# Optimization experiments

Hardware: AMD Instinct MI355X
Metric: run time of the kernel (lower is better)

## Reference

```python
"""Hybrid decoder trunk: 4 interleaved post-norm (DeepNorm) residual layers.

Layer i uses token mixer (i mod 2):
  0 -> DSA-style sparse attention: a lightweight token indexer scores every causal key,
       each query keeps the top-k keys (k = min(256, L/4)), gathers them and runs GQA softmax
       attention over the gathered keys only; partial rotary (first quarter of each head dim).
  1 -> GLA: gated linear attention with a low-rank data-dependent diagonal forget gate,
       chunked form (exact intra-chunk decay + recurrent inter-chunk state via lax.scan).
Every layer is followed by a dense squared-ReLU MLP. Each sub-layer:
  x <- LayerNorm(alpha * x + sublayer(x)),  alpha = (2*DEPTH)**0.25.

Inputs:  x (BATCH, SEQ, D_MODEL) float32, positions (BATCH, SEQ) int32, stacked per-layer weights.
Output:  (BATCH, SEQ, D_MODEL).
"""
import jax, jax.numpy as jnp
from jax import lax

D_MODEL = 1024
BATCH = 4
SEQ = 8192
DEPTH = 4

A_HEADS = 16
A_KV_HEADS = 4
A_HEAD_DIM = 64
A_REP = A_HEADS // A_KV_HEADS
IDX_HEADS = 8
IDX_DIM = 64
IDX_TOPK_MAX = 256
Q_BLOCK = 128
A_Q = A_HEADS * A_HEAD_DIM
A_KV = A_KV_HEADS * A_HEAD_DIM
A_IN = A_Q + 2 * A_KV + IDX_HEADS * IDX_DIM + IDX_DIM + IDX_HEADS
A_SPLITS = (A_Q, A_Q + A_KV, A_Q + 2 * A_KV, A_Q + 2 * A_KV + IDX_HEADS * IDX_DIM,
            A_Q + 2 * A_KV + IDX_HEADS * IDX_DIM + IDX_DIM)

B_HEADS = 4
B_DK = D_MODEL // 2 // B_HEADS
B_DV = D_MODEL // B_HEADS
B_GATE_RANK = 16
B_GATE_TAU = 16.0
B_CHUNK = 64
B_QK = B_HEADS * B_DK
B_V = B_HEADS * B_DV
B_IN = 2 * B_QK + 2 * B_V + B_GATE_RANK
B_SPLITS = (B_QK, 2 * B_QK, 2 * B_QK + B_V, 2 * B_QK + 2 * B_V)

D_FF = 4 * D_MODEL

ROPE_THETA = 500000.0
ROT_DIM = A_HEAD_DIM // 4
LN_EPS = 1e-5
RMS_EPS = 1e-6
DN_ALPHA = (2 * DEPTH) ** 0.25
DN_BETA = (8 * DEPTH) ** -0.25
N_A_LAYERS = (DEPTH + 1) // 2
N_B_LAYERS = DEPTH // 2


def layer_norm(x, g, b):
    xf = x.astype(jnp.float32)
    mu = jnp.mean(xf, axis=-1, keepdims=True)
    var = jnp.mean(jnp.square(xf - mu), axis=-1, keepdims=True)
    return ((xf - mu) * lax.rsqrt(var + LN_EPS) * g + b).astype(x.dtype)


def rotary_tables(positions):
    inv = ROPE_THETA ** (-jnp.arange(0, ROT_DIM, 2, dtype=jnp.float32) / ROT_DIM)
    ang = positions.astype(jnp.float32)[..., None] * inv
    return jnp.cos(ang), jnp.sin(ang)


def partial_rotary(t, cos, sin):
    half = cos.shape[-1]
    shape = cos.shape[:2] + (1,) * (t.ndim - 3) + (half,)
    c = cos.reshape(shape)
    s = sin.reshape(shape)
    t1 = t[..., :half].astype(jnp.float32)
    t2 = t[..., half:2 * half].astype(jnp.float32)
    return jnp.concatenate([(t1 * c - t2 * s).astype(t.dtype),
                            (t2 * c + t1 * s).astype(t.dtype),
                            t[..., 2 * half:]], axis=-1)


def dsa_mixer(x, cos, sin, w_in, w_o):
    bsz, L, _ = x.shape
    top_k = min(IDX_TOPK_MAX, L // 4)
    proj = x @ w_in
    q, k, v, iq, ik, iw = jnp.split(proj, A_SPLITS, axis=-1)
    q = partial_rotary(q.reshape(bsz, L, A_HEADS, A_HEAD_DIM), cos, sin)
    k = partial_rotary(k.reshape(bsz, L, A_KV_HEADS, A_HEAD_DIM), cos, sin)
    v = v.reshape(bsz, L, A_KV_HEADS, A_HEAD_DIM)
    iq = partial_rotary(iq.reshape(bsz, L, IDX_HEADS, IDX_DIM), cos, sin)
    ik = partial_rotary(ik, cos, sin)
    iw = iw.astype(jnp.float32) * IDX_HEADS ** -0.5
    key_idx = jnp.arange(L)

    def block(i):
        start = i * Q_BLOCK
        q_idx = start + jnp.arange(Q_BLOCK)
        iq_b = lax.dynamic_slice_in_dim(iq, start, Q_BLOCK, axis=1)
        iw_b = lax.dynamic_slice_in_dim(iw, start, Q_BLOCK, axis=1)
        s = jnp.einsum('bqhd,bsd->bqhs', iq_b, ik, preferred_element_type=jnp.float32) * IDX_DIM ** -0.5
        score = jnp.einsum('bqh,bqhs->bqs', iw_b, jax.nn.relu(s))
        causal = key_idx[None, :] <= q_idx[:, None]
        score = jnp.where(causal[None], score, -jnp.inf)
        _, sel = lax.top_k(score, top_k)
        valid = sel <= q_idx[None, :, None]
        k_sel = jax.vmap(lambda kk, ii: kk[ii])(k, sel)
        v_sel = jax.vmap(lambda vv, ii: vv[ii])(v, sel)
        q_b = lax.dynamic_slice_in_dim(q, start, Q_BLOCK, axis=1).reshape(bsz, Q_BLOCK, A_KV_HEADS, A_REP, A_HEAD_DIM)
        logits = jnp.einsum('bqgrd,bqkgd->bqgrk', q_b, k_sel, preferred_element_type=jnp.float32) * A_HEAD_DIM ** -0.5
        logits = jnp.where(valid[:, :, None, None, :], logits, -jnp.inf)
        p = jax.nn.softmax(logits, axis=-1)
        o = jnp.einsum('bqgrk,bqkgd->bqgrd', p.astype(v.dtype), v_sel)
        return o.reshape(bsz, Q_BLOCK, A_Q)

    out = lax.map(block, jnp.arange(L // Q_BLOCK))
    out = out.transpose(1, 0, 2, 3).reshape(bsz, L, A_Q)
    return out @ w_o


def gla_mixer(x, w_in, w_a2, b_a, g_norm, w_o):
    bsz, L, _ = x.shape
    n_c = L // B_CHUNK
    proj = x @ w_in
    q, k, v, r, a_low = jnp.split(proj, B_SPLITS, axis=-1)
    log_a = jax.nn.log_sigmoid((a_low @ w_a2 + b_a).astype(jnp.float32)) / B_GATE_TAU

    def to_chunks(t, d):
        return t.astype(jnp.float32).reshape(bsz, n_c, B_CHUNK, B_HEADS, d).transpose(1, 0, 3, 2, 4)

    qc = to_chunks(q, B_DK) * B_DK ** -0.5
    kc = to_chunks(k, B_DK)
    vc = to_chunks(v, B_DV)
    gc = to_chunks(log_a, B_DK)
    mask = jnp.tril(jnp.ones((B_CHUNK, B_CHUNK), dtype=bool))

    def step(state, inp):
        qi, ki, vi, gi = inp
        b = jnp.cumsum(gi, axis=2)
        b_last = b[:, :, -1:, :]
        diff = jnp.where(mask[None, None, :, :, None], b[:, :, :, None, :] - b[:, :, None, :, :], -jnp.inf)
        attn = jnp.einsum('bhid,bhjd,bhijd->bhij', qi, ki, jnp.exp(diff))
        intra = jnp.einsum('bhij,bhje->bhie', attn, vi)
        inter = jnp.einsum('bhid,bhde->bhie', qi * jnp.exp(b), state)
        new_state = jnp.exp(b_last)[:, :, 0, :, None] * state + jnp.einsum('bhjd,bhje->bhde', ki * jnp.exp(b_last - b), vi)
        return new_state, intra + inter

    state0 = jnp.zeros((bsz, B_HEADS, B_DK, B_DV), jnp.float32)
    _, outs = lax.scan(step, state0, (qc, kc, vc, gc))
    o = outs.transpose(1, 0, 3, 2, 4).reshape(bsz, L, B_HEADS, B_DV)
    o = o * lax.rsqrt(jnp.mean(jnp.square(o), axis=-1, keepdims=True) + RMS_EPS) * g_norm
    gate = jax.nn.silu(r.astype(jnp.float32).reshape(bsz, L, B_HEADS, B_DV))
    y = (o * gate).reshape(bsz, L, B_V).astype(x.dtype)
    return y @ w_o


def squared_relu_mlp(x, w_up, w_down):
    return jnp.square(jax.nn.relu(x @ w_up)) @ w_down


def setup_inputs(seed: int = 0) -> dict:
    key = jax.random.key(seed)
    ks = jax.random.split(key, 16)
    f32 = jnp.float32

    def nrm(k, shape, fan_in, scale=1.0):
        return jax.random.normal(k, shape, f32) * (scale * fan_in ** -0.5)

    x = jax.random.normal(ks[0], (BATCH, SEQ, D_MODEL), f32)
    positions = jnp.broadcast_to(jnp.arange(SEQ, dtype=jnp.int32), (BATCH, SEQ))
    a_w_in = nrm(ks[1], (N_A_LAYERS, D_MODEL, A_IN), D_MODEL)
    a_w_o = nrm(ks[2], (N_A_LAYERS, A_Q, D_MODEL), A_Q, DN_BETA)
    b_w_in = nrm(ks[3], (N_B_LAYERS, D_MODEL, B_IN), D_MODEL)
    b_w_a2 = nrm(ks[4], (N_B_LAYERS, B_GATE_RANK, B_QK), B_GATE_RANK)
    b_b_a = 0.1 * jax.random.normal(ks[5], (N_B_LAYERS, B_QK), f32)
    b_g_norm = 1.0 + 0.02 * jax.random.normal(ks[6], (N_B_LAYERS, B_DV), f32)
    b_w_o = nrm(ks[7], (N_B_LAYERS, B_V, D_MODEL), B_V, DN_BETA)
    ln_mix_g = 1.0 + 0.02 * jax.random.normal(ks[8], (DEPTH, D_MODEL), f32)
    ln_mix_b = 0.02 * jax.random.normal(ks[9], (DEPTH, D_MODEL), f32)
    mlp_w_up = nrm(ks[10], (DEPTH, D_MODEL, D_FF), D_MODEL)
    mlp_w_down = nrm(ks[11], (DEPTH, D_FF, D_MODEL), D_FF, DN_BETA)
    ln_mlp_g = 1.0 + 0.02 * jax.random.normal(ks[12], (DEPTH, D_MODEL), f32)
    ln_mlp_b = 0.02 * jax.random.normal(ks[13], (DEPTH, D_MODEL), f32)
    return {'x': x, 'positions': positions, 'a_w_in': a_w_in, 'a_w_o': a_w_o,
            'b_w_in': b_w_in, 'b_w_a2': b_w_a2, 'b_b_a': b_b_a, 'b_g_norm': b_g_norm, 'b_w_o': b_w_o,
            'ln_mix_g': ln_mix_g, 'ln_mix_b': ln_mix_b, 'mlp_w_up': mlp_w_up, 'mlp_w_down': mlp_w_down,
            'ln_mlp_g': ln_mlp_g, 'ln_mlp_b': ln_mlp_b}


def reference(x, positions, a_w_in, a_w_o, b_w_in, b_w_a2, b_b_a, b_g_norm, b_w_o,
              ln_mix_g, ln_mix_b, mlp_w_up, mlp_w_down, ln_mlp_g, ln_mlp_b):
    cos, sin = rotary_tables(positions)
    h = x
    for i in range(DEPTH):
        j = i // 2
        if i % 2 == 0:
            mix = dsa_mixer(h, cos, sin, a_w_in[j], a_w_o[j])
        else:
            mix = gla_mixer(h, b_w_in[j], b_w_a2[j], b_b_a[j], b_g_norm[j], b_w_o[j])
        h = layer_norm(DN_ALPHA * h + mix, ln_mix_g[i], ln_mix_b[i])
        h = layer_norm(DN_ALPHA * h + squared_relu_mlp(h, mlp_w_up[i], mlp_w_down[i]), ln_mlp_g[i], ln_mlp_b[i])
    return h
```

## Files before the change

### kernel.hip

```cpp
#include <hip/hip_runtime.h>
#include <hip/hip_cooperative_groups.h>
#include <cstdio>
#include <cstdint>
namespace cg = cooperative_groups;
namespace pg8 {
#define PG8_LAS __attribute__((address_space(3)))
typedef unsigned short bf16_t;
typedef short bf16x8 __attribute__((ext_vector_type(8)));
typedef float f32x4 __attribute__((ext_vector_type(4)));
typedef unsigned u32x4 __attribute__((ext_vector_type(4)));
constexpr int BM = 256, BK = 64, HALF = 128, HTB = HALF * BK * 2  , STAGE_BYTES = 8 * HTB, NXCD = 8, WGM = 8;

__host__ __device__ __forceinline__ int lds_byte(int r, int c) { const int st = (r >> 4) * 2 + (c >> 5), rr = r & 15, cc = c & 31, ob = rr * 64 + cc * 2; return st * 1024 + (ob ^ (((ob >> 9) & 1) << 5)); }
__host__ __device__ __forceinline__ void stage_rc(int b, int& R, int& C) { const int st = b / 1024, sb = b % 1024, swz = sb ^ (((sb >> 9) & 1) << 5); R = (st >> 1) * 16 + swz / 64; C = (st & 1) * 32 + (swz % 64) / 2; }
__host__ __device__ __forceinline__ int perm32(int rho) { const int n = rho >> 4, i = rho & 15; return 8 * (i >> 2) + 4 * n + (i & 3); }

struct Unit { int pm, pn; };
struct Gemm { const bf16_t* A; const bf16_t* Bt; int M, N, K, lda; };

struct StaticOrder {
    int nM, nN, nwg, G, c;
    __host__ __device__ void init(int M, int N, int G_, int c_) { nM = M / BM; nN = N / BM; nwg = nM * nN; G = G_; c = c_; }
    __host__ __device__ bool next(int i, Unit& u) const {
        const long L = (long)i * G + c; if (L >= nwg) return false;
// ... 322 lines not shown
      for (int i = 0; i < 8; ++i) qz[i] = 0; }
    const int qg = fr >> 2;
#define QF(st) ((((st) >> 1) == qg) ? (((st) & 1) ? qb : qa) : qz)
    const bf16_t* kbase = proj + (size_t)(b * SEQ) * AINP + 1024 + fq * 8;
    const int ntl = (nsel + 15) >> 4;
    f32x4 sacc[16];
#pragma unroll
    for (int jt = 0; jt < 16; ++jt) {
        f32x4 acc = (f32x4){0.f, 0.f, 0.f, 0.f};
        if (jt < ntl) { const int kidx = sl[jt * 16 + fr]; const bf16_t* kr = kbase + (size_t)kidx * AINP;
#pragma unroll
            for (int st = 0; st < 8; ++st) acc = MFMA16(*(const bf16x8*)(kr + st * 32), QF(st), acc); }
#pragma unroll
        for (int j = 0; j < 4; ++j) if (jt * 16 + 4 * fq + j >= nsel) acc[j] = -INFINITY;
        sacc[jt] = acc;
    }
#undef QF
    float mx = -INFINITY;
#pragma unroll
    for (int jt = 0; jt < 16; ++jt) mx = fmaxf(mx, fmaxf(fmaxf(sacc[jt][0], sacc[jt][1]), fmaxf(sacc[jt][2], sacc[jt][3])));
    mx = fmaxf(mx, __shfl_xor(mx, 16)); mx = fmaxf(mx, __shfl_xor(mx, 32));
    float sum = 0.f; bf16x8 pf[8];
#pragma unroll
    for (int s = 0; s < 8; ++s) { float p[8];
#pragma unroll
        for (int j = 0; j < 4; ++j) { p[j] = __builtin_amdgcn_exp2f((sacc[2 * s][j] - mx) * (0.125f * 1.4426950408889634f)); p[4 + j] = __builtin_amdgcn_exp2f((sacc[2 * s + 1][j] - mx) * (0.125f * 1.4426950408889634f)); }
        u32x4 pw; pw.x = pk2(p[0], p[1]); pw.y = pk2(p[2], p[3]); pw.z = pk2(p[4], p[5]); pw.w = pk2(p[6], p[7]);
        sum += ((p[0] + p[1]) + (p[2] + p[3])) + ((p[4] + p[5]) + (p[6] + p[7]));
        pf[s] = __builtin_bit_cast(bf16x8, pw); }
    sum += __shfl_xor(sum, 16); sum += __shfl_xor(sum, 32);
    const float inv = 1.f / sum;
    f32x4 oacc[16];
#pragma unroll
    for (int dt = 0; dt < 16; ++dt) oacc[dt] = (f32x4){0.f, 0.f, 0.f, 0.f};
    const bf16_t* vbase = proj + (size_t)(b * SEQ) * AINP + 1280 + (lane & 31) * 8;
    const unsigned traddr = (unsigned)(size_t)vimg + (unsigned)((8 * fq + ((lane >> 2) & 3)) * VROW + 8 * (lane & 3));
    u32x4 vld[16];
#define VGATHER(S) { _Pragma("unroll") for (int u = 0; u < 16; ++u) { const int rho = u * 2 + (lane >> 5); const int fqr = rho >> 3, j = rho & 7; \
        const int pos = (2 * (S) + (j >> 2)) * 16 + 4 * fqr + (j & 3); const int kidx = sl[pos]; vld[u] = *(const u32x4*)(vbase + (size_t)kidx * AINP); } }
    VGATHER(0)
#pragma unroll
    for (int s = 0; s < 8; ++s) {
        if (2 * s < ntl) {
#pragma unroll
            for (int u = 0; u < 16; ++u) { const int rho = u * 2 + (lane >> 5); *(LAS u32x4*)(vimg + rho * VROW + (lane & 31) * 16) = vld[u]; }
            if (s < 7) { if (2 * (s + 1) < ntl) VGATHER(s + 1) }
            LDS_WAIT();
            s16x4 t8[8];
#define PV4(T0) tr_read8<(T0) * 32>(traddr, t8); \
            oacc[T0] = MFMA16(pf[s], __builtin_shufflevector(t8[0], t8[1], 0, 1, 2, 3, 4, 5, 6, 7), oacc[T0]); \
            oacc[T0 + 1] = MFMA16(pf[s], __builtin_shufflevector(t8[2], t8[3], 0, 1, 2, 3, 4, 5, 6, 7), oacc[T0 + 1]); \
            oacc[T0 + 2] = MFMA16(pf[s], __builtin_shufflevector(t8[4], t8[5], 0, 1, 2, 3, 4, 5, 6, 7), oacc[T0 + 2]); \
            oacc[T0 + 3] = MFMA16(pf[s], __builtin_shufflevector(t8[6], t8[7], 0, 1, 2, 3, 4, 5, 6, 7), oacc[T0 + 3]);
            PV4(0) PV4(4) PV4(8) PV4(12)
#undef PV4
        }
    }
#undef VGATHER
    float ivj[4];
#pragma unroll
    for (int j = 0; j < 4; ++j) ivj[j] = __shfl(inv, 4 * fq + j);
#pragma unroll
    for (int dt = 0; dt < 16; ++dt) if (fq == (dt >> 2)) {
#pragma unroll
        for (int j = 0; j < 4; ++j) ao[(size_t)tok * DM + (4 * fq + j) * 64 + (dt & 3) * 16 + fr] = (bf16_t)f2bf(oacc[dt][j] * ivj[j]); }
}
#define CNT16(V, EXPR) ({ int c_ = 0; _Pragma("unroll") for (int i_ = 0; i_ < 16; ++i_) { const unsigned x_ = V[i_]; (void)x_; c_ += __popcll(__ballot(EXPR)); } c_; })
DI void dsa_phase(LAS unsigned char* lds, const bf16_t* proj, bf16_t* ao) {
    LAS unsigned* samp = (LAS unsigned*)(lds + D_SAMP); LAS unsigned* cval = (LAS unsigned*)(lds + D_CVAL); LAS unsigned short* cidx = (LAS unsigned short*)(lds + D_CIDX);
    LAS unsigned short* sel = (LAS unsigned short*)(lds + D_SEL); LAS unsigned* ctl = (LAS unsigned*)(lds + D_CTL);
    const int tid0 = my_tid(), wid = __builtin_amdgcn_readfirstlane(tid0 >> 6);
    const int bid0 = my_bid(), G0 = gridDim.x; const bool xmap = (G0 == 256);
    const int gfirst = xmap ? ((bid0 & 7) >> 1) * 1024 + (bid0 >> 3) + 32 * (bid0 & 1) : bid0, gstep = xmap ? 64 : G0, gend = xmap ? ((bid0 & 7) >> 1) * 1024 + 1024 : NTOK / 8;
    for (int g = gfirst; g < gend; g += gstep) {
        int lane = tid0 & 63; asm volatile("" : "+v"(lane));
        const int r = lane & 31, h = lane >> 5, tid = wid * 64 + lane;
        const int tok0 = g * 8, b = tok0 >> 13, s0 = tok0 & (SEQ - 1);
        const int ntile = (s0 + 8 + 31) >> 5;
        const bf16_t* kp0 = proj + (size_t)(b * SEQ + r) * AINP + 2048 + 8 * h;
        bf16x8 a0[4], a1[4]; float w0[4][4], w1[4][4];
        load_iq(proj, tok0, r, h, a0, w0); load_iq(proj, tok0 + 4, r, h, a1, w1);
        for (int st = wid; st < 32; st += 8) {
            const int kt = (st >> 1) * 16 + (st & 1); const int key = kt * 32 + r;
            unsigned u[4] = {0u, 0u, 0u, 0u};
            if (kt < ntile) { bf16x8 bb[4]; load_ik(kp0, kt, bb); float s4[4];
                score_tile(a0, bb, w0, s4); u[0] = sortable(h ? s4[2] : s4[0]); u[1] = sortable(h ? s4[3] : s4[1]);
                score_tile(a1, bb, w1, s4); u[2] = sortable(h ? s4[2] : s4[0]); u[3] = sortable(h ? s4[3] : s4[1]); }
#pragma unroll
            for (int e = 0; e < 4; ++e) { const int q = 4 * (e >> 1) + 2 * h + (e & 1); samp[q * 1024 + st * 32 + r] = (key > s0 + q) ? 0u : u[e]; }
        }
        __syncthreads();
        {   const int q = wid, n = s0 + q + 1; unsigned thr = 1u;
            if (n > 1024) { const int rem = n & 511; const int ns = 64 * (n >> 9) + (rem < 64 ? rem : 64); int rs = (448 * ns + n - 1) / n; rs = rs < 8 ? 8 : rs;
                unsigned sv[16];
#pragma unroll
                for (int i = 0; i < 16; ++i) sv[i] = samp[q * 1024 + lane + 64 * i];
                unsigned T = 0u;
                for (int bit = 31; bit >= 0; --bit) { const unsigned cand = T | (1u << bit); const int c = CNT16(sv, x_ >= cand); if (c >= rs) T = cand; }
                thr = T > 1u ? T : 1u; }
            if (lane == 0) { ctl[q] = thr; ctl[16 + q] = 0u; } }
        __syncthreads();
        {   unsigned th[4], cl[4] = {0u, 0u, 0u, 0u}, ch[4] = {0u, 0u, 0u, 0u};
#pragma unroll
            for (int e = 0; e < 4; ++e) th[e] = ctl[4 * (e >> 1) + 2 * h + (e & 1)];
            bf16x8 bb[4]; load_ik(kp0, wid < ntile ? wid : ntile - 1, bb);
            for (int kt = wid; kt < ntile; kt += 8) {
                bf16x8 nb[4]; load_ik(kp0, (kt + 8 < ntile) ? kt + 8 : ntile - 1, nb);
                const int key = kt * 32 + r; unsigned u[4]; float s4[4];
                score_tile(a0, bb, w0, s4); u[0] = sortable(h ? s4[2] : s4[0]); u[1] = sortable(h ? s4[3] : s4[1]);
                score_tile(a1, bb, w1, s4); u[2] = sortable(h ? s4[2] : s4[0]); u[3] = sortable(h ? s4[3] : s4[1]);
#pragma unroll
                for (int e = 0; e < 4; ++e) { const int q = 4 * (e >> 1) + 2 * h + (e & 1); const unsigned uu = (key > s0 + q) ? 0u : u[e];
                    const bool pass = uu >= th[e]; const unsigned long long m = __ballot(pass);
                    if (m) { const unsigned mlo = (unsigned)m, mhi = (unsigned)(m >> 32); const unsigned mh = h ? mhi : mlo, base = h ? ch[e] : cl[e];
                        if (pass) { const unsigned p = base + __popc(mh & ((1u << r) - 1u)); if (p < 128u) { const int ix = q * D_CAP + wid * 128 + (int)p; cval[ix] = uu; cidx[ix] = (unsigned short)key; } }
                        cl[e] += __popc(mlo); ch[e] += __popc(mhi); } }
#pragma unroll
                for (int ks = 0; ks < 4; ++ks) bb[ks] = nb[ks];
            }
            if (lane == 0) {
#pragma unroll
                for (int e = 0; e < 4; ++e) { ctl[24 + (4 * (e >> 1) + (e & 1)) * 8 + wid] = cl[e]; ctl[24 + (4 * (e >> 1) + 2 + (e & 1)) * 8 + wid] = ch[e]; } } }
        __syncthreads();
        int nsel = 0; bool fb = false;
        {   asm volatile("" : "+v"(lane)); const unsigned long long ltm = (1ull << lane) - 1ull;
            const int q = wid; LAS unsigned short* sl = sel + q * 256; const unsigned thr = ctl[q];
            unsigned cw[8], cnt = 0u; bool ovf = false;
#pragma unroll
            for (int w = 0; w < 8; ++w) { cw[w] = ctl[24 + q * 8 + w]; cnt += cw[w]; ovf = ovf || (cw[w] > 128u); }
            if (ovf || (thr > 1u && cnt < 256u)) { fb = true; if (lane == 0) ctl[16 + q] = 1u; }
            else { unsigned cv[16], ci[16];
#pragma unroll
                for (int i = 0; i < 16; ++i) { const unsigned o = (i & 1) * 64 + lane; const bool in = o < cw[i >> 1]; const int ix = q * D_CAP + (i >> 1) * 128 + (int)o;
                    cv[i] = in ? cval[ix] : 0u; ci[i] = in ? (unsigned)cidx[ix] : 0xffffu; }
                unsigned T = 0u, I = 0xffffu;
                if (cnt <= 256u) nsel = (int)cnt;
                else { nsel = 256;
                    for (int bit = 31; bit >= 0; --bit) { const unsigned cand = T | (1u << bit); const int c = CNT16(cv, x_ >= cand); if (c >= 256) T = cand; }
                    const int cgt = CNT16(cv, x_ > T), ceq = CNT16(cv, x_ == T), need = 256 - cgt;
                    if (ceq > need) { I = 0u;
                        for (int bit = 13; bit >= 0; --bit) { const unsigned cand = I | (1u << bit); int c = 0;
#pragma unroll
                            for (int i = 0; i < 16; ++i) c += __popcll(__ballot(cv[i] == T && ci[i] < cand));
                            if (c < need) I = cand; } } }
                int base = 0;
#pragma unroll
                for (int i = 0; i < 16; ++i) { const bool take = cv[i] > T || (cv[i] == T && ci[i] <= I && T != 0u); const unsigned long long mt = __ballot(take);
                    if (take) sl[base + __popcll(mt & ltm)] = (unsigned short)ci[i]; base += __popcll(mt); }
#pragma unroll
                for (int i = 0; i < 4; ++i) { const int p = lane + 64 * i; if (p >= nsel) sl[p] = (unsigned short)0; } }
            LDS_WAIT(); }
        __syncthreads();
        if (!fb) dsa_attend(proj, ao, tok0 + wid, b, nsel, sel + wid * 256, lds + wid * D_IMG, lane);
        __syncthreads();
        for (int q = 0; q < 8; ++q) {
            if (ctl[16 + q] == 0u) continue;
            LAS unsigned* row = (LAS unsigned*)lds; const int n = s0 + q + 1, ntq = (n + 31) >> 5, nround = (ntq * 32 + 255) & ~255;
            bf16x8 af[4]; float wf[4][4]; load_iq(proj, tok0 + (q & 4), r, h, af, wf);
            for (int kt = wid; kt < ntq; kt += 8) { bf16x8 bb[4]; load_ik(kp0, kt, bb); float s4[4];
                score_tile(af, bb, wf, s4);
                const int key = kt * 32 + r; const int ql = q & 3; const float sv = (ql == 0) ? s4[0] : (ql == 1) ? s4[1] : (ql == 2) ? s4[2] : s4[3];
                if (h == 0) row[key] = (key >= n) ? 0u : sortable(sv); }
            for (int i = ntq * 32 + tid; i < nround; i += 512) row[i] = 0u;
            __syncthreads();
            if (wid == 0) { full_select(row, nround, sel, lane); LDS_WAIT(); dsa_attend(proj, ao, tok0 + q, b, 256, sel, lds + D_FBIMG, lane); }
            __syncthreads();
        }
    }
}
constexpr int G_ALOW = 0, G_BC = 4096, G_TOT = 36864, G_KST = 38912, G_VT = 57344, G_QI = 94208, G_KI = 111616, G_AT = 129024, G_PART = 138240;
DI void gla_gate(LAS unsigned char* lds, const bf16_t* proj, const float* w_a2, const float* b_a, int t0, int hh, int tid) {
    LAS float* alow = (LAS float*)(lds + G_ALOW); LAS float* bc = (LAS float*)(lds + G_BC); LAS float* tot = (LAS float*)(lds + G_TOT);
    for (int i = tid; i < 1024; i += 512) alow[i] = bf1(proj[(size_t)(t0 + (i >> 4)) * BINP + 3072 + (i & 15)]);
    __syncthreads();
    const int d = tid & 127, jg = tid >> 7;
    float wv[16];
#pragma unroll
    for (int rr = 0; rr < 16; ++rr) wv[rr] = w_a2[rr * 512 + hh * 128 + d];
    const float bias = b_a[hh * 128 + d];
    float gl[16]; float run = 0.f;
#pragma unroll
    for (int jj = 0; jj < 16; ++jj) { const LAS f32x4* ap = (const LAS f32x4*)(alow + (jg * 16 + jj) * 16); float z = bias;
#pragma unroll
        for (int q4 = 0; q4 < 4; ++q4) { const f32x4 av = ap[q4]; z += av.x * wv[4 * q4] + av.y * wv[4 * q4 + 1] + av.z * wv[4 * q4 + 2] + av.w * wv[4 * q4 + 3]; }
        const float ls = fminf(z, 0.f) - __logf(1.f + __expf(-fabsf(z)));
        run += ls * 0.0625f; gl[jj] = run; }
    tot[jg * 128 + d] = run;
    __syncthreads();
    float off = 0.f;
#pragma unroll
    for (int q = 0; q < 3; ++q) if (q < jg) off += tot[q * 128 + d];
#pragma unroll
    for (int jj = 0; jj < 16; ++jj) bc[(jg * 16 + jj) * 128 + d] = off + gl[jj];
    __syncthreads();
}
DI void gla_load_vt(LAS unsigned char* lds, const bf16_t* proj, int t0, int hh, int tid) {
    LAS bf16_t* vt = (LAS bf16_t*)(lds + G_VT);
    for (int it = tid; it < 2048; it += 512) { const int j = it >> 5, e0 = (it & 31) * 8;
        const u32x4 vv = *(const u32x4*)(proj + (size_t)(t0 + j) * BINP + 1024 + hh * 256 + e0);
        vt[(e0 + 0) * 72 + j] = (bf16_t)(vv.x & 0xffffu); vt[(e0 + 1) * 72 + j] = (bf16_t)(vv.x >> 16); vt[(e0 + 2) * 72 + j] = (bf16_t)(vv.y & 0xffffu); vt[(e0 + 3) * 72 + j] = (bf16_t)(vv.y >> 16);
        vt[(e0 + 4) * 72 + j] = (bf16_t)(vv.z & 0xffffu); vt[(e0 + 5) * 72 + j] = (bf16_t)(vv.z >> 16); vt[(e0 + 6) * 72 + j] = (bf16_t)(vv.w & 0xffffu); vt[(e0 + 7) * 72 + j] = (bf16_t)(vv.w >> 16); }
}
DI void gla_g1(LAS unsigned char* lds, const bf16_t* proj, const float* w_a2, const float* b_a, bf16_t* DS, float* DEC) {
    const int tid = my_tid(), wid = tid >> 6, lane = tid & 63, r = lane & 31, h = lane >> 5;
    LAS float* bc = (LAS float*)(lds + G_BC); LAS bf16_t* kst = (LAS bf16_t*)(lds + G_KST); LAS bf16_t* vt = (LAS bf16_t*)(lds + G_VT);
    for (int unit = my_bid_v(); unit < 2048; unit += gridDim.x) {
        const int b = unit >> 9, hh = (unit >> 7) & 3, c = unit & 127, t0 = b * SEQ + c * 64;
        gla_gate(lds, proj, w_a2, b_a, t0, hh, tid);
        for (int it = tid; it < 1024; it += 512) { const int j = it >> 4, d0 = (it & 15) * 8;
            const u32x4 kv = *(const u32x4*)(proj + (size_t)(t0 + j) * BINP + 512 + hh * 128 + d0);
            const unsigned kw[4] = {kv.x, kv.y, kv.z, kv.w};
#pragma unroll
            for (int i = 0; i < 8; ++i) { const int d = d0 + i; const float kf = (i & 1) ? bfhi(kw[i >> 1]) : bflo(kw[i >> 1]);
                kst[d * 72 + j] = (bf16_t)f2bf(kf * __expf(bc[63 * 128 + d] - bc[j * 128 + d])); } }
        gla_load_vt(lds, proj, t0, hh, tid);
        if (tid < 128) DEC[(size_t)unit * 128 + tid] = __expf(bc[63 * 128 + tid]);
        __syncthreads();
        bf16x8 a[4];
#pragma unroll
        for (int ks = 0; ks < 4; ++ks) a[ks] = *(const LAS bf16x8*)(vt + (32 * wid + r) * 72 + ks * 16 + 8 * h);
#pragma unroll
        for (int nt = 0; nt < 4; ++nt) { f32x16 x;
#pragma unroll
            for (int i = 0; i < 16; ++i) x[i] = 0.f;
#pragma unroll
            for (int ks = 0; ks < 4; ++ks) x = MFMA32(a[ks], *(const LAS bf16x8*)(kst + (nt * 32 + r) * 72 + ks * 16 + 8 * h), x);
#pragma unroll
            for (int i = 0; i < 16; ++i) DS[((size_t)unit * 256 + 32 * wid + crow(i, h)) * 128 + nt * 32 + r] = (bf16_t)f2bf(x[i]); }
        __syncthreads();
    }
}
DI void gla_g2(bf16_t* DS, const float* DEC, int gtid, int gt) {
    for (int idx = gtid; idx < 131072; idx += gt) {
        const int bh = idx >> 13, e = (idx >> 5) & 255, d0 = (idx & 31) * 4;
        bf16_t* p = DS + ((size_t)(bh * 128) * 256 + e) * 128 + d0; const float* dp = DEC + (size_t)bh * 128 * 128 + d0;
        float S0 = 0.f, S1 = 0.f, S2 = 0.f, S3 = 0.f;
#pragma unroll 8
        for (int c = 0; c < 128; ++c) { const u32x2 v = *(const u32x2*)(p + (size_t)c * 32768); const f32x4 dc = *(const f32x4*)(dp + c * 128);
            u32x2 o; o.x = pk2(S0, S1); o.y = pk2(S2, S3); *(u32x2*)(p + (size_t)c * 32768) = o;
            S0 = dc.x * S0 + bflo(v.x); S1 = dc.y * S1 + bfhi(v.x); S2 = dc.z * S2 + bflo(v.y); S3 = dc.w * S3 + bfhi(v.y); }
    }
}
DI void gla_g3(LAS unsigned char* lds, bf16_t* proj, const float* w_a2, const float* b_a, const float* g_norm, const bf16_t* DS) {
    const int tid = my_tid(), wid = tid >> 6, lane = tid & 63, r = lane & 31, h = lane >> 5;
    LAS float* bc = (LAS float*)(lds + G_BC); LAS bf16_t* vt = (LAS bf16_t*)(lds + G_VT); LAS bf16_t* qi = (LAS bf16_t*)(lds + G_QI); LAS bf16_t* ki = (LAS bf16_t*)(lds + G_KI);
    LAS bf16_t* at = (LAS bf16_t*)(lds + G_AT); LAS float* part = (LAS float*)(lds + G_PART);
    for (int unit = my_bid_v(); unit < 2048; unit += gridDim.x) {
        const int b = unit >> 9, hh = (unit >> 7) & 3, c = unit & 127, t0 = b * SEQ + c * 64;
        gla_gate(lds, proj, w_a2, b_a, t0, hh, tid);
        for (int it = tid; it < 1024; it += 512) { const int j = it >> 4, d0 = (it & 15) * 8;
            const bf16_t* rp = proj + (size_t)(t0 + j) * BINP + hh * 128 + d0;
            const u32x4 qv = *(const u32x4*)rp, kv = *(const u32x4*)(rp + 512);
            const f32x4 b0 = *(const LAS f32x4*)(bc + j * 128 + d0), b1 = *(const LAS f32x4*)(bc + j * 128 + d0 + 4);
            const float bv[8] = {b0.x, b0.y, b0.z, b0.w, b1.x, b1.y, b1.z, b1.w};
            const unsigned qw[4] = {qv.x, qv.y, qv.z, qv.w}, kw[4] = {kv.x, kv.y, kv.z, kv.w};
            float qo[8], ko[8];
#pragma unroll
            for (int i = 0; i < 8; ++i) { const float qf = (i & 1) ? bfhi(qw[i >> 1]) : bflo(qw[i >> 1]), kf = (i & 1) ? bfhi(kw[i >> 1]) : bflo(kw[i >> 1]);
                qo[i] = qf * 0.08838834764831845f * __expf(bv[i]); ko[i] = kf * __expf(-bv[i]); }
            u32x4 qp, kp; qp.x = pk2(qo[0], qo[1]); qp.y = pk2(qo[2], qo[3]); qp.z = pk2(qo[4], qo[5]); qp.w = pk2(qo[6], qo[7]);
            kp.x = pk2(ko[0], ko[1]); kp.y = pk2(ko[2], ko[3]); kp.z = pk2(ko[4], ko[5]); kp.w = pk2(ko[6], ko[7]);
            *(LAS u32x4*)(qi + j * 136 + d0) = qp; *(LAS u32x4*)(ki + j * 136 + d0) = kp; }
        gla_load_vt(lds, proj, t0, hh, tid);
        __syncthreads();
        if (wid < 4) { const int it_ = wid >> 1, jt = wid & 1; f32x16 x;
#pragma unroll
            for (int i = 0; i < 16; ++i) x[i] = 0.f;
#pragma unroll
            for (int ks = 0; ks < 8; ++ks) x = MFMA32(*(const LAS bf16x8*)(qi + (it_ * 32 + r) * 136 + ks * 16 + 8 * h), *(const LAS bf16x8*)(ki + (jt * 32 + r) * 136 + ks * 16 + 8 * h), x);
#pragma unroll
            for (int i = 0; i < 16; ++i) { const int ii = it_ * 32 + crow(i, h), jj = jt * 32 + r; at[ii * 72 + jj] = (bf16_t)((jj <= ii) ? f2bf(x[i]) : 0u); } }
        __syncthreads();
        f32x16 o0, o1;
#pragma unroll
        for (int i = 0; i < 16; ++i) { o0[i] = 0.f; o1[i] = 0.f; }
#pragma unroll
        for (int ks = 0; ks < 4; ++ks) { const bf16x8 a = *(const LAS bf16x8*)(vt + (32 * wid + r) * 72 + ks * 16 + 8 * h);
            o0 = MFMA32(a, *(const LAS bf16x8*)(at + r * 72 + ks * 16 + 8 * h), o0); o1 = MFMA32(a, *(const LAS bf16x8*)(at + (32 + r) * 72 + ks * 16 + 8 * h), o1); }
        { const bf16_t* sp = DS + ((size_t)unit * 256 + 32 * wid + r) * 128 + 8 * h;
#pragma unroll
          for (int ks = 0; ks < 8; ++ks) { const bf16x8 a = *(const bf16x8*)(sp + ks * 16);
            o0 = MFMA32(a, *(const LAS bf16x8*)(qi + r * 136 + ks * 16 + 8 * h), o0); o1 = MFMA32(a, *(const LAS bf16x8*)(qi + (32 + r) * 136 + ks * 16 + 8 * h), o1); } }
        float ss0 = 0.f, ss1 = 0.f;
#pragma unroll
        for (int i = 0; i < 16; ++i) { ss0 += o0[i] * o0[i]; ss1 += o1[i] * o1[i]; }
        ss0 += __shfl_xor(ss0, 32); ss1 += __shfl_xor(ss1, 32);
        if (h == 0) { part[wid * 64 + r] = ss0; part[wid * 64 + 32 + r] = ss1; }
        __syncthreads();
        float t0s = 0.f, t1s = 0.f;
#pragma unroll
        for (int w = 0; w < 8; ++w) { t0s += part[w * 64 + r]; t1s += part[w * 64 + 32 + r]; }
        const float rs0 = 1.f / sqrtf(t0s * (1.f / 256.f) + 1e-6f), rs1 = 1.f / sqrtf(t1s * (1.f / 256.f) + 1e-6f);
#pragma unroll
        for (int gi = 0; gi < 4; ++gi) { const int e0 = 32 * wid + 8 * gi + 4 * h; const f32x4 gn = *(const f32x4*)(g_norm + e0);
#pragma unroll
            for (int nt = 0; nt < 2; ++nt) { bf16_t* yp = proj + (size_t)(t0 + nt * 32 + r) * BINP + 2048 + hh * 256 + e0; const u32x2 rv = *(const u32x2*)yp;
                const float rs = nt ? rs1 : rs0; const float rr[4] = {bflo(rv.x), bfhi(rv.x), bflo(rv.y), bfhi(rv.y)}; const float gv[4] = {gn.x, gn.y, gn.z, gn.w}; float y[4];
#pragma unroll
                for (int jj = 0; jj < 4; ++jj) { const float o = nt ? o1[4 * gi + jj] : o0[4 * gi + jj]; y[jj] = o * rs * gv[jj] * (rr[jj] / (1.f + __expf(-rr[jj]))); }
                u32x2 w2; w2.x = pk2(y[0], y[1]); w2.y = pk2(y[2], y[3]); *(u32x2*)yp = w2; } }
        __syncthreads();
    }
}
struct Args { const float* in[15]; float* out; unsigned char* ws; };
constexpr int CTX_OFF = LDS_BYTES - 256;
DI unsigned long long ctx_ld(LAS unsigned char* lds, int i) {
    volatile LAS unsigned* p = (volatile LAS unsigned*)(lds + CTX_OFF) + 2 * i; unsigned lo = p[0], hi = p[1];
    lo = __builtin_amdgcn_readfirstlane(lo); hi = __builtin_amdgcn_readfirstlane(hi); return ((unsigned long long)hi << 32) | lo;
}
#define CPTR(T, i) ((T)ctx_ld(lds, (i)))
#define GSYNC() cg::this_grid().sync()
__global__ void __launch_bounds__(512, 2) fwd(Args a) {
    extern __shared__ __attribute__((aligned(16))) unsigned char lds_raw[];
    LAS unsigned char* lds = (LAS unsigned char*)(unsigned)0u;
    if ((unsigned)(size_t)(LAS unsigned char*)lds_raw != 0u) return;
    if (threadIdx.x == 0) { LAS unsigned long long* c = (LAS unsigned long long*)(lds + CTX_OFF);
#pragma unroll
        for (int i = 0; i < 15; ++i) c[i] = (unsigned long long)a.in[i];
        c[15] = (unsigned long long)a.out; c[16] = (unsigned long long)a.ws; }
    __syncthreads();
    {
#ifndef NO_P0
            const int tid = my_tid(), lane = tid & 63, wid = __builtin_amdgcn_readfirstlane(tid >> 6), bid = my_bid(), G = gridDim.x;
            const int gw = bid * 8 + wid, ngw = G * 8, gtid = bid * 512 + tid, gt = G * 512;
            unsigned char* ws = CPTR(unsigned char*, 16);
            LAS float* scr = (LAS float*)(lds + wid * 16640);
            for (int j = 0; j < 2; ++j) {
                transpose_matrix(CPTR(const float*, 2) + (size_t)j * 1024 * AIN, 1024, AIN, AINP, (bf16_t*)(ws + OFF_AIN + j * SZ_AIN), scr, gw, ngw, lane);
                transpose_matrix(CPTR(const float*, 3) + (size_t)j * 1024 * 1024, 1024, 1024, 1024, (bf16_t*)(ws + OFF_AO + j * SZ_SQ), scr, gw, ngw, lane);
                transpose_matrix(CPTR(const float*, 4) + (size_t)j * 1024 * BIN, 1024, BIN, BINP, (bf16_t*)(ws + OFF_BIN + j * SZ_BIN), scr, gw, ngw, lane);
                transpose_matrix(CPTR(const float*, 8) + (size_t)j * 1024 * 1024, 1024, 1024, 1024, (bf16_t*)(ws + OFF_BO + j * SZ_SQ), scr, gw, ngw, lane); }
            for (int i = 0; i < 4; ++i) {
                transpose_matrix(CPTR(const float*, 11) + (size_t)i * 1024 * FF, 1024, FF, FF, (bf16_t*)(ws + OFF_UP + i * SZ_FF), scr, gw, ngw, lane);
                transpose_matrix(CPTR(const float*, 12) + (size_t)i * FF * 1024, FF, 1024, 1024, (bf16_t*)(ws + OFF_DN + i * SZ_FF), scr, gw, ngw, lane); }
            rot_table(CPTR(const int*, 1), (float*)(ws + WS_ROT), gtid, gt);
            const float* x = CPTR(const float*, 0); bf16_t* hb = (bf16_t*)(ws + WS_HB);
            for (size_t i = gtid; i < (size_t)NTOK * DM / 8; i += gt) { const f32x4 v0 = ((const f32x4*)x)[2 * i], v1 = ((const f32x4*)x)[2 * i + 1];
                u32x4 w; w.x = pk2(v0.x, v0.y); w.y = pk2(v0.z, v0.w); w.z = pk2(v1.x, v1.y); w.w = pk2(v1.z, v1.w); ((u32x4*)hb)[i] = w; }
#endif
    }
    GSYNC();
    enum { K_P0, K_GB, K_ROT, K_DSA, K_G1, K_G2, K_G3, K_GR, K_LN };
    int s = 0, k = 0;
    for (;;) {
        int kind, cnt;
        if (s & 1) { cnt = 3; kind = k == 0 ? K_GB : k == 1 ? K_GR : K_LN; }
        else if ((s & 2) == 0) { cnt = 5; kind = k == 0 ? K_GB : k == 1 ? K_ROT : k == 2 ? K_DSA : k == 3 ? K_GR : K_LN; }
        else { cnt = 6; kind = k == 0 ? K_GB : k == 1 ? K_G1 : k == 2 ? K_G2 : k == 3 ? K_G3 : k == 4 ? K_GR : K_LN; }
        if (kind == K_GB) {
            const int L = s >> 1, sub = s & 1, mix = L & 1, j = L >> 1;
            unsigned char* ws = CPTR(unsigned char*, 16);
            pg8::Gemm g; pg8::EpiBf16R E;
            g.A = (const bf16_t*)(ws + WS_HB); g.M = NTOK; g.K = 1024; g.lda = 1024; E.O = (bf16_t*)(ws + WS_R);
            if (sub == 0) { g.Bt = mix ? (const bf16_t*)(ws + OFF_BIN + j * SZ_BIN) : (const bf16_t*)(ws + OFF_AIN + j * SZ_AIN); g.N = mix ? BINP : AINP; E.act = 0; }
            else { g.Bt = (const bf16_t*)(ws + OFF_UP + L * SZ_FF); g.N = FF; E.act = 2; }
            E.ldc = g.N;
            pg8::StaticOrder S; S.init(NTOK, g.N, gridDim.x, (int)blockIdx.x);
#ifndef NO_GEMM
            pg8::gemm_phase<pg8::EpiBf16R, pg8::StaticOrder, true, true>(lds, g, S, E);
#endif
        } else if (kind == K_ROT) {
#ifndef NO_ROT
            const int tid = my_tid(), bid = my_bid(); unsigned char* ws = CPTR(unsigned char*, 16);
            rotary_phase((bf16_t*)(ws + WS_R), (const float*)(ws + WS_ROT), bid * 512 + tid, (int)gridDim.x * 512);
#endif
        } else if (kind == K_DSA) {
#ifndef NO_DSA
            unsigned char* ws = CPTR(unsigned char*, 16); dsa_phase(lds, (const bf16_t*)(ws + WS_R), (bf16_t*)(ws + WS_AO));
#endif
        } else if (kind == K_G1) {
#ifndef NO_G1
            const int j = s >> 2; unsigned char* ws = CPTR(unsigned char*, 16);
            gla_g1(lds, (const bf16_t*)(ws + WS_R), CPTR(const float*, 5) + (size_t)j * 16 * 512, CPTR(const float*, 6) + j * 512, (bf16_t*)(ws + WS_DS), (float*)(ws + WS_DEC));
#endif
        } else if (kind == K_G2) {
#ifndef NO_G2
            const int tid = my_tid(), bid = my_bid(); unsigned char* ws = CPTR(unsigned char*, 16);
            gla_g2((bf16_t*)(ws + WS_DS), (const float*)(ws + WS_DEC), bid * 512 + tid, (int)gridDim.x * 512);
#endif
        } else if (kind == K_G3) {
#ifndef NO_G3
            const int j = s >> 2; unsigned char* ws = CPTR(unsigned char*, 16);
            gla_g3(lds, (bf16_t*)(ws + WS_R), CPTR(const float*, 5) + (size_t)j * 16 * 512, CPTR(const float*, 6) + j * 512, CPTR(const float*, 7) + j * 256, (const bf16_t*)(ws + WS_DS));
#endif
        } else if (kind == K_GR) {
            const int L = s >> 1, sub = s & 1, mix = L & 1, j = L >> 1;
            unsigned char* ws = CPTR(unsigned char*, 16); float* out = CPTR(float*, 15);
            pg8::Gemm g; pg8::EpiResid E;
            g.M = NTOK; g.N = 1024;
            if (sub == 0) { g.K = 1024; E.base = (L == 0) ? CPTR(const float*, 0) : out;
                if (mix) { g.A = (const bf16_t*)(ws + WS_R) + 2048; g.lda = BINP; g.Bt = (const bf16_t*)(ws + OFF_BO + j * SZ_SQ); }
                else { g.A = (const bf16_t*)(ws + WS_AO); g.lda = 1024; g.Bt = (const bf16_t*)(ws + OFF_AO + j * SZ_SQ); } }
            else { g.A = (const bf16_t*)(ws + WS_R); g.lda = FF; g.K = FF; g.Bt = (const bf16_t*)(ws + OFF_DN + L * SZ_FF); E.base = out; }
            E.out = out; E.ldc = 1024; E.alpha = DN_ALPHA;
            pg8::StaticOrder S; S.init(NTOK, 1024, gridDim.x, (int)blockIdx.x);
#ifndef NO_GEMM
            pg8::gemm_phase<pg8::EpiResid, pg8::StaticOrder, true, true>(lds, g, S, E);
#endif
        } else {
#ifndef NO_LN
            const int tid = my_tid(), lane = tid & 63, wid = __builtin_amdgcn_readfirstlane(tid >> 6), bid = my_bid();
            const int L = s >> 1, sub = s & 1; unsigned char* ws = CPTR(unsigned char*, 16);
            ln_phase(CPTR(float*, 15), (bf16_t*)(ws + WS_HB), CPTR(const float*, sub ? 13 : 9) + L * 1024, CPTR(const float*, sub ? 14 : 10) + L * 1024, bid * 8 + wid, (int)gridDim.x * 8, lane);
#endif
        }
        if (s == 7 && k == cnt - 1) break;
        GSYNC();
        if (++k == cnt) { k = 0; ++s; }
    }
}
extern "C" void kernel_launch(void* const* d_in, const int* in_sizes, int n_in, void* d_out, int out_size, void* d_ws, size_t ws_size, hipStream_t stream) {
    static int grid = 0;
    if (grid == 0) {
        if (n_in != 15 || out_size != NTOK * DM || ws_size < WS_END) { fprintf(stderr, "kernel_launch: unexpected shapes (n_in %d out %d ws %zu)\n", n_in, out_size, ws_size); grid = -1; return; }
        int dev = 0, cus = 0, per_cu = 0;
        (void)hipGetDevice(&dev); (void)hipDeviceGetAttribute(&cus, hipDeviceAttributeMultiprocessorCount, dev);
        if (hipFuncSetAttribute((const void*)fwd, hipFuncAttributeMaxDynamicSharedMemorySize, LDS_BYTES) != hipSuccess) { fprintf(stderr, "kernel_launch: hipFuncSetAttribute failed\n"); grid = -1; return; }
        if (hipOccupancyMaxActiveBlocksPerMultiprocessor(&per_cu, (const void*)fwd, 512, LDS_BYTES) != hipSuccess || per_cu < 1) { fprintf(stderr, "kernel_launch: occupancy query gave %d\n", per_cu); per_cu = 1; }
        (void)hipGetLastError();
        grid = cus * per_cu;
    }
    if (grid < 0) return;
    Args a{};
    for (int i = 0; i < 15; ++i) a.in[i] = (const float*)d_in[i];
    a.out = (float*)d_out; a.ws = (unsigned char*)d_ws;
    void* args[] = {&a};
    hipError_t e = hipLaunchCooperativeKernel((const void*)fwd, dim3(grid), dim3(512), args, LDS_BYTES, stream);
    if (e != hipSuccess) fprintf(stderr, "kernel_launch: cooperative launch failed: %s (grid %d)\n", hipGetErrorString(e), grid);
}
```

Measured before the change: 8.947 ms.

## Replace cooperative grid sync with hierarchical per-XCD atomic barrier

```diff
diff --git a/kernel.hip b/kernel.hip
--- a/kernel.hip
+++ b/kernel.hip
@@ -648,6 +648,74 @@
         __syncthreads();
     }
 }
+#define XB_TMO      128
+#define XB_XCNT(j)  (256  + 64 * (j))
+#define XB_XSUB(j)  (1280 + 64 * (j))
+#define XB_XGEN(j)  (2304 + 64 * (j))
+#define XB_TOP      3328
+#define XB_TOPGEN   3392
+#define XCD_BAR_WORDS 3456
+#define XB_SPIN_CAP (1u << 18)
+
+__device__ __forceinline__ unsigned xb_ld(unsigned* p)              { return __hip_atomic_load(p, __ATOMIC_RELAXED, __HIP_MEMORY_SCOPE_AGENT); }
+__device__ __forceinline__ unsigned xb_add(unsigned* p, unsigned v) { return __hip_atomic_fetch_add(p, v, __ATOMIC_RELAXED, __HIP_MEMORY_SCOPE_AGENT); }
+__device__ __forceinline__ unsigned xb_xcc_id() { return (unsigned)__builtin_amdgcn_s_getreg((3 << 11) | 20) & 0xFu; }
+#define XB_SPIN(cond, bar) do { unsigned _sp = 0; while (cond) { __builtin_amdgcn_s_sleep(1); \
+    if ((++_sp & 255u) == 0u) { if (xb_ld(&(bar)[XB_TMO])) break; if (_sp > XB_SPIN_CAP) { atomicAdd(&(bar)[XB_TMO], 1u); break; } } } } while (0)
+
+struct XcdBarrier {
+    unsigned* bar; unsigned x;
+    volatile LAS unsigned* st;
+};
+
+__device__ __forceinline__ XcdBarrier xcd_barrier_post(unsigned* bar, volatile LAS unsigned* st) {
+    XcdBarrier b; b.bar = bar; b.x = xb_xcc_id(); b.st = st;
+    if (threadIdx.x == 0) (void)xb_add(&bar[XB_XCNT(b.x)], 1u);
+    return b;
+}
+__device__ __forceinline__ void xcd_barrier_complete(unsigned* bar, unsigned x, unsigned& nloc, unsigned& nx) {
+    const unsigned G = gridDim.x * gridDim.y * gridDim.z;
+    unsigned sum, cnt, mine, sp = 0u;
+    for (;;) {
+        sum = 0u; cnt = 0u; mine = 0u;
+#pragma unroll
+        for (unsigned j = 0; j < 16; ++j) { const unsigned c = xb_ld(&bar[XB_XCNT(j)]); sum += c; cnt += (c > 0u) ? 1u : 0u; mine = (j == x) ? c : mine; }
+        if (sum == G) break;
+        __builtin_amdgcn_s_sleep(1);
+        if ((++sp & 255u) == 0u) { if (xb_ld(&bar[XB_TMO])) break; if (sp > XB_SPIN_CAP) { atomicAdd(&bar[XB_TMO], 1u); break; } }
+    }
+    nloc = mine > 0u ? mine : 1u; nx = cnt > 0u ? cnt : 1u;
+}
+
+__device__ __forceinline__ void xcd_barrier(const XcdBarrier& b) {
+    asm volatile("s_waitcnt vmcnt(0)" ::: "memory");
+    __syncthreads();
+    if (threadIdx.x == 0) {
+        unsigned* bar = b.bar;
+        __builtin_amdgcn_s_waitcnt(0);
+        unsigned nloc = b.st[0], nx = b.st[1];
+        if (nloc == 0u) { xcd_barrier_complete(bar, b.x, nloc, nx); b.st[0] = nloc; b.st[1] = nx; }
+        const unsigned old = xb_add(&bar[XB_XSUB(b.x)], 1u);
+        const unsigned gen = old / nloc;
+        if (old + 1u == (gen + 1u) * nloc) {
+            __builtin_amdgcn_fence(__ATOMIC_RELEASE, "agent");
+            asm volatile("s_waitcnt vmcnt(0)" ::: "memory");
+            const unsigned og = xb_add(&bar[XB_TOP], 1u);
+            const unsigned tg = og / nx;
+            if (og + 1u == (tg + 1u) * nx) xb_add(&bar[XB_TOPGEN], 1u);
+            else XB_SPIN(xb_ld(&bar[XB_TOPGEN]) == tg, bar);
+            __builtin_amdgcn_fence(__ATOMIC_ACQUIRE, "agent");
+            xb_add(&bar[XB_XGEN(b.x)], 1u);
+            asm volatile("s_waitcnt vmcnt(0)" ::: "memory");
+        } else {
+            XB_SPIN(xb_ld(&bar[XB_XGEN(b.x)]) == gen, bar);
+            __builtin_amdgcn_fence(__ATOMIC_ACQUIRE, "agent");
+            asm volatile("s_waitcnt vmcnt(0)" ::: "memory");
+        }
+    }
+    __syncthreads();
+}
+
 struct Args { const float* in[15]; float* out; unsigned char* ws; };
 constexpr int CTX_OFF = LDS_BYTES - 256;
 DI unsigned long long ctx_ld(LAS unsigned char* lds, int i) {
@@ -655,7 +723,9 @@
     lo = __builtin_amdgcn_readfirstlane(lo); hi = __builtin_amdgcn_readfirstlane(hi); return ((unsigned long long)hi << 32) | lo;
 }
 #define CPTR(T, i) ((T)ctx_ld(lds, (i)))
-#define GSYNC() cg::this_grid().sync()
+#define GSYNC_CG() cg::this_grid().sync()
+#define XB_LDS_OFF (CTX_OFF + 208)
+#define GSYNC() { XcdBarrier xb_; xb_.bar = CPTR(unsigned*, 16); xb_.x = xb_xcc_id(); xb_.st = (volatile LAS unsigned*)(lds + XB_LDS_OFF); xcd_barrier(xb_); }
 __global__ void __launch_bounds__(512, 2) fwd(Args a) {
     extern __shared__ __attribute__((aligned(16))) unsigned char lds_raw[];
     LAS unsigned char* lds = (LAS unsigned char*)(unsigned)0u;
@@ -663,8 +733,10 @@
     if (threadIdx.x == 0) { LAS unsigned long long* c = (LAS unsigned long long*)(lds + CTX_OFF);
 #pragma unroll
         for (int i = 0; i < 15; ++i) c[i] = (unsigned long long)a.in[i];
-        c[15] = (unsigned long long)a.out; c[16] = (unsigned long long)a.ws; }
+        c[15] = (unsigned long long)a.out; c[16] = (unsigned long long)a.ws;
+        ((LAS unsigned*)(lds + XB_LDS_OFF))[0] = 0u; ((LAS unsigned*)(lds + XB_LDS_OFF))[1] = 0u; }
     __syncthreads();
+    (void)xcd_barrier_post(CPTR(unsigned*, 16), (volatile LAS unsigned*)(lds + XB_LDS_OFF));
     {
 #ifndef NO_P0
             const int tid = my_tid(), lane = tid & 63, wid = __builtin_amdgcn_readfirstlane(tid >> 6), bid = my_bid(), G = gridDim.x;
@@ -685,7 +757,7 @@
                 u32x4 w; w.x = pk2(v0.x, v0.y); w.y = pk2(v0.z, v0.w); w.z = pk2(v1.x, v1.y); w.w = pk2(v1.z, v1.w); ((u32x4*)hb)[i] = w; }
 #endif
     }
-    GSYNC();
+    GSYNC_CG();
     enum { K_P0, K_GB, K_ROT, K_DSA, K_G1, K_G2, K_G3, K_GR, K_LN };
     int s = 0, k = 0;
     for (;;) {
@@ -767,6 +839,7 @@
         grid = cus * per_cu;
     }
     if (grid < 0) return;
+    if (hipMemsetAsync(d_ws, 0, 16384, stream) != hipSuccess) { fprintf(stderr, "kernel_launch: memset of the barrier words failed\n"); return; }
     Args a{};
     for (int i = 0; i < 15; ++i) a.in[i] = (const float*)d_in[i];
     a.out = (float*)d_out; a.ws = (unsigned char*)d_ws;
```

Result: faster. 8.224 ms (-8.1%).
